# Performance work log

Measured on AMD Instinct MI355X. Metric: run time of the kernel, lower is better.

The kernel has to match this reference:

```python
import jax, jax.numpy as jnp
from jax import lax
import numpy as np


D_MODEL = 1024
BATCH = 8
SEQ = 4096
DEPTH = 4

GRID_W = 64
CTX_LEN = 256
MIXER_KINDS = ('rwkv7', 'rglru', 'natten')
RMS_EPS = 1e-6

RW_HEAD_DIM = 64
RW_HEADS = D_MODEL // RW_HEAD_DIM
RW_LORA = 64
RW_GN_EPS = 64e-5

LRU_WIDTH = 1408
LRU_BLOCKS = 16
LRU_BLOCK_DIM = LRU_WIDTH // LRU_BLOCKS
LRU_CONV = 4
LRU_C = 8.0

NA_HEAD_DIM = 64
NA_HEADS = D_MODEL // NA_HEAD_DIM
NA_WIDTH = NA_HEADS * NA_HEAD_DIM
WIN_H = 8
WIN_W = 16
ROPE_THETA = 10000.0


def rms_norm(x, g, eps=RMS_EPS):
    xf = x.astype(jnp.float32)
    xf = xf * lax.rsqrt(jnp.mean(xf * xf, axis=-1, keepdims=True) + eps)
    return xf.astype(x.dtype) * g


def centred_shift(h):
    prev = jnp.pad(h[:, :-1], ((0, 0), (1, 0), (0, 0)))
    nxt = jnp.pad(h[:, 1:], ((0, 0), (0, 1), (0, 0)))
    return 0.5 * (prev + nxt)


def rwkv7_project(h, p):
    B, T, D = h.shape
    heads = lambda t: t.reshape(B, T, RW_HEADS, RW_HEAD_DIM)
    xx = centred_shift(h) - h
    mu = p['mu']
    xr, xw, xk, xv, xa, xg = [h + xx * mu[j] for j in range(6)]
    w_in = p['w_in']
    r = heads(xr @ w_in[0])
    k = heads(xk @ w_in[1])
    v = heads(xv @ w_in[2])
    gate = jax.nn.silu(xg @ w_in[3])
    k_k = p['k_ka'][0].reshape(RW_HEADS, RW_HEAD_DIM)
    k_a = p['k_ka'][1].reshape(RW_HEADS, RW_HEAD_DIM)
    kkf = (k * k_k).astype(jnp.float32)
    kk = (kkf / jnp.maximum(jnp.sqrt(jnp.sum(kkf * kkf, -1, keepdims=True)), 1e-12)).astype(k.dtype)
    b0, down, up = p['lora_b0'], p['lora_down'], p['lora_up']
    decay, a, k_dir = [], [], []
    for d in range(2):
        w_log = -jax.nn.softplus(-(b0[d, 0] + jnp.tanh(xw @ down[d, 0]) @ up[d, 0])) - 0.5
        a_d = heads(jax.nn.sigmoid(b0[d, 1] + (xa @ down[d, 1]) @ up[d, 1]))
        decay.append(heads(jnp.exp(-jnp.exp(w_log))))
        a.append(a_d)
        k_dir.append(k * (1.0 + (a_d - 1.0) * k_a))
    return dict(r=r, v=v, kk=kk, decay=decay, a=a, k=k_dir, gate=gate)


def rwkv7_scan(proj, d, s0, reverse):
    def step(S, inp):
        r_t, w_t, k_t, kk_t, a_t, v_t = inp
        sa = jnp.einsum('bhvk,bhk->bhv', S, -kk_t)
        S = (S * w_t[:, :, None, :] + sa[..., None] * (kk_t * a_t)[:, :, None, :]
             + v_t[..., None] * k_t[:, :, None, :])
        return S, jnp.einsum('bhvk,bhk->bhv', S, r_t)
    xs = tuple(jnp.moveaxis(t, 1, 0) for t in
               (proj['r'], proj['decay'][d], proj['k'][d], proj['kk'], proj['a'][d], proj['v']))
    s_final, ys = lax.scan(step, s0, xs, reverse=reverse)
    return jnp.moveaxis(ys, 0, 1), s_final


def rwkv7_output(proj, y, p):
    B, T, H, Dh = y.shape
    yf = y.astype(jnp.float32)
    mean = jnp.mean(yf, -1, keepdims=True)
    var = jnp.mean(jnp.square(yf - mean), -1, keepdims=True)
    yn = ((yf - mean) * lax.rsqrt(var + RW_GN_EPS)).astype(y.dtype).reshape(B, T, H * Dh)
    yn = yn * p['gn'][0] + p['gn'][1]
    r, v, r_k = proj['r'], proj['v'], p['r_k']
    bonus = (jnp.sum(r * proj['k'][0] * r_k, -1, keepdims=True)
             + jnp.sum(r * proj['k'][1] * r_k, -1, keepdims=True)) * v
    return ((yn + bonus.reshape(B, T, H * Dh)) * proj['gate']) @ p['w_out']


def rwkv7_mixer(h_l, h_c, p, ctx_out):
    proj_c = rwkv7_project(h_c, p)
    proj_l = rwkv7_project(h_l, p)
    s0 = jnp.zeros((h_l.shape[0], RW_HEADS, RW_HEAD_DIM, RW_HEAD_DIM), h_l.dtype)
    ys_c, ys_l = [], []
    for d in range(2):
        rev = d == 1
        y_c, s_c = rwkv7_scan(proj_c, d, s0, rev)
        y_l, _ = rwkv7_scan(proj_l, d, s_c, rev)
        ys_c.append(y_c)
        ys_l.append(y_l)
    out_l = rwkv7_output(proj_l, ys_l[0] + ys_l[1], p)
    out_c = rwkv7_output(proj_c, ys_c[0] + ys_c[1], p) if ctx_out else None
    return out_l, out_c


def depthwise_conv_centred(x, w, b):
    T = x.shape[1]
    xp = jnp.pad(x, ((0, 0), (LRU_CONV // 2, LRU_CONV - 1 - LRU_CONV // 2), (0, 0)))
    out = b + xp[:, 0:T] * w[0]
    for j in range(1, LRU_CONV):
        out = out + xp[:, j:j + T] * w[j]
    return out


def block_diag(x, w, b):
    B, T, _ = x.shape
    xb = x.reshape(B, T, LRU_BLOCKS, LRU_BLOCK_DIM)
    return jnp.einsum('btnc,ncd->btnd', xb, w).reshape(B, T, LRU_WIDTH) + b


def rglru_coeffs(x, p, d):
    r = jax.nn.sigmoid(block_diag(x, p['gate_w'][d, 0], p['gate_b'][d, 0]))
    i = jax.nn.sigmoid(block_diag(x, p['gate_w'][d, 1], p['gate_b'][d, 1]))
    log_a = -LRU_C * r * jax.nn.softplus(-p['lam'][d])
    a = jnp.exp(log_a)
    b = jnp.sqrt(-jnp.expm1(2.0 * log_a)) * (i * x)
    return a, b


def linear_scan(a, b, h0, reverse):
    def combine(e1, e2):
        a1, b1 = e1
        a2, b2 = e2
        return a1 * a2, a2 * b1 + b2
    a_cum, b_cum = lax.associative_scan(combine, (a, b), axis=1, reverse=reverse)
    h = a_cum * h0[:, None, :] + b_cum
    final = h[:, 0] if reverse else h[:, -1]
    return h, final


def rglru_mixer(h_l, h_c, p, ctx_out):
    def pre(h):
        z = h @ p['w_in']
        xr, g = z[..., :LRU_WIDTH], z[..., LRU_WIDTH:]
        return depthwise_conv_centred(xr, p['conv_w'], p['conv_b']), jax.nn.silu(g)
    x_c, g_c = pre(h_c)
    x_l, g_l = pre(h_l)
    h0 = jnp.zeros((h_l.shape[0], LRU_WIDTH), h_l.dtype)
    hs_c, hs_l = [], []
    for d in range(2):
        rev = d == 1
        a, b = rglru_coeffs(x_c, p, d)
        hc, hc_final = linear_scan(a, b, h0, rev)
        a, b = rglru_coeffs(x_l, p, d)
        hl, _ = linear_scan(a, b, hc_final, rev)
        hs_c.append(hc)
        hs_l.append(hl)
    out_l = ((hs_l[0] + hs_l[1]) * g_l) @ p['w_out']
    out_c = ((hs_c[0] + hs_c[1]) * g_c) @ p['w_out'] if ctx_out else None
    return out_l, out_c


def axial_rope(x, row, col):
    half = x.shape[-1] // 2
    nfreq = half // 2
    inv = ROPE_THETA ** (-jnp.arange(nfreq, dtype=jnp.float32) / nfreq)
    def rot(xp, pos):
        ang = pos.astype(jnp.float32)[:, None] * inv
        cos = jnp.cos(ang)[None, :, None, :]
        sin = jnp.sin(ang)[None, :, None, :]
        x1, x2 = xp[..., :nfreq], xp[..., nfreq:]
        return jnp.concatenate([x1 * cos - x2 * sin, x1 * sin + x2 * cos], -1).astype(x.dtype)
    return jnp.concatenate([rot(x[..., :half], row), rot(x[..., half:], col)], -1)


def natten_mixer(h_l, h_c, p, ctx_out):
    B, T, _ = h_l.shape
    rows = T // GRID_W
    kh = min(WIN_H, rows)
    H, Dh = NA_HEADS, NA_HEAD_DIM
    scale = Dh ** -0.5

    def project(h):
        n = h.shape[1]
        q, k, v, g = jnp.split(h @ p['w_in'], 4, axis=-1)
        q = rms_norm(q.reshape(B, n, H, Dh), p['qk_g'][0])
        k = rms_norm(k.reshape(B, n, H, Dh), p['qk_g'][1])
        return q, k, v.reshape(B, n, H, Dh), jax.nn.silu(g)

    q_c, k_c, v_c, g_c = project(h_c)
    q_l, k_l, v_l, g_l = project(h_l)
    pos = jnp.arange(T)
    row, col = pos // GRID_W, pos % GRID_W
    q_rot = axial_rope(q_l, row, col)
    k_rot = axial_rope(k_l, row, col)
    to_rows = lambda t: jnp.moveaxis(t.reshape(B, rows, GRID_W, H, Dh), 1, 0)
    k_grid = k_rot.reshape(B, rows, GRID_W, H, Dh)
    v_grid = v_l.reshape(B, rows, GRID_W, H, Dh)

    cols = np.arange(GRID_W)
    c_start = np.clip(cols - WIN_W // 2, 0, GRID_W - WIN_W)
    col_ok = (cols[None, :] >= c_start[:, None]) & (cols[None, :] < c_start[:, None] + WIN_W)
    col_ok = jnp.asarray(col_ok)[:, None, :]
    dc_idx = np.clip(cols[None, :] - cols[:, None] + WIN_W - 1, 0, 2 * WIN_W - 2)
    n_band = kh * GRID_W

    def row_block(args):
        r, q_r, q_p = args
        start = jnp.clip(r - kh // 2, 0, rows - kh)
        k_band = lax.dynamic_slice_in_dim(k_grid, start, kh, axis=1)
        v_band = lax.dynamic_slice_in_dim(v_grid, start, kh, axis=1)
        s_band = jnp.einsum('bqhd,bikhd->bhqik', q_r, k_band).astype(jnp.float32) * scale
        dr_idx = start + jnp.arange(kh) - r + WIN_H - 1
        bias = p['rpb'][:, dr_idx[None, :, None], dc_idx[:, None, :]]
        s_band = jnp.where(col_ok, s_band + bias.astype(jnp.float32), -jnp.inf)
        s_band = s_band.reshape(B, H, GRID_W, n_band)
        s_ctx = jnp.einsum('bqhd,bchd->bhqc', q_p, k_c).astype(jnp.float32) * scale
        prob = jax.nn.softmax(jnp.concatenate([s_band, s_ctx], -1), axis=-1).astype(v_l.dtype)
        o = jnp.einsum('bhqj,bjhd->bqhd', prob[..., :n_band], v_band.reshape(B, n_band, H, Dh))
        return o + jnp.einsum('bhqc,bchd->bqhd', prob[..., n_band:], v_c)

    o = lax.map(row_block, (jnp.arange(rows), to_rows(q_rot), to_rows(q_l)))
    o = jnp.moveaxis(o, 0, 1).reshape(B, T, NA_WIDTH)
    out_l = (o * g_l) @ p['w_out']
    out_c = None
    if ctx_out:
        s = jnp.einsum('bqhd,bkhd->bhqk', q_c, k_c).astype(jnp.float32) * scale
        prob = jax.nn.softmax(s, axis=-1).astype(v_c.dtype)
        o_c = jnp.einsum('bhqk,bkhd->bqhd', prob, v_c).reshape(B, h_c.shape[1], NA_WIDTH)
        out_c = (o_c * g_c) @ p['w_out']
    return out_l, out_c


MIXERS = {'rwkv7': rwkv7_mixer, 'rglru': rglru_mixer, 'natten': natten_mixer}


def layer_forward(x, ctx, c_act, cctx_act, p, kind, ctx_out):
    mod_l = c_act @ p['ada_w'] + p['ada_b']
    mod_c = cctx_act @ p['ada_w'] + p['ada_b']
    shift_l, scale_l, gate_l = jnp.split(mod_l[:, None, :], 3, axis=-1)
    shift_c, scale_c, gate_c = jnp.split(mod_c, 3, axis=-1)
    h_l = rms_norm(x, p['norm_g']) * (1.0 + scale_l) + shift_l
    h_c = rms_norm(ctx, p['norm_g']) * (1.0 + scale_c) + shift_c
    y_l, y_c = MIXERS[kind](h_l, h_c, p, ctx_out)
    x = x + gate_l * y_l
    if ctx_out:
        ctx = ctx + gate_c * y_c
    return x, ctx


def _normal(key, shape, scale):
    return scale * jax.random.normal(key, shape, jnp.float32)


def _ada_params(ks, pre):
    return {
        pre + 'norm_g': 1.0 + _normal(ks[0], (D_MODEL,), 0.02),
# ... rest of the reference not shown
```

## Files before the change

kernel.hip:

```cpp
#include <hip/hip_runtime.h>
#include <hip/hip_cooperative_groups.h>
#include <cstdio>
#include <cstdint>
namespace cg = cooperative_groups;

#ifndef N_LAUNCH_MODE
#define N_LAUNCH_MODE 1
#endif

typedef unsigned short bf16_t;
typedef short bf16x8 __attribute__((ext_vector_type(8)));
typedef float f32x4 __attribute__((ext_vector_type(4)));
typedef float f32x16 __attribute__((ext_vector_type(16)));
typedef float f32x2 __attribute__((ext_vector_type(2)));
typedef unsigned u32x4 __attribute__((ext_vector_type(4)));
typedef unsigned u32x2 __attribute__((ext_vector_type(2)));

#define DEVI __device__ __forceinline__

constexpr int D = 1024, NB = 8, SEQ = 4096, CTX = 256;
constexpr int ML = NB * SEQ;
constexpr int MC = NB * CTX;
constexpr int MT = ML + MC;
constexpr int LW = 1408;
// ... 35 lines not shown
constexpr size_t OFF_HS0 = OFF_BIG;
constexpr size_t OFF_XR = OFF_BIG + SZ_LRU;
constexpr size_t OFF_GG = OFF_XR + SZ_LRU;
constexpr size_t OFF_HS1 = OFF_GG + SZ_LRU;
static_assert(OFF_HS1 + SZ_LRU <= WS_END, "lru overlay");
static_assert(WS_END <= (size_t)536870912, "ws");

struct Params {
  const float* in[45];
  float* out;
  char* ws;
  int ph_lo, ph_hi;
};

DEVI u32x4 mk4(unsigned a, unsigned b, unsigned c, unsigned d) { u32x4 r = {a, b, c, d}; return r; }
DEVI float bf_lo(unsigned u) { return __uint_as_float(u << 16); }
DEVI float bf_hi(unsigned u) { return __uint_as_float(u & 0xffff0000u); }
DEVI float bf2f(bf16_t h) { return __uint_as_float(((unsigned)h) << 16); }
DEVI unsigned pk_bf16(float lo, float hi) { unsigned r; asm("v_cvt_pk_bf16_f32 %0, %1, %2" : "=v"(r) : "v"(lo), "v"(hi)); return r; }
DEVI bf16_t f2bf(float f) { return (bf16_t)(pk_bf16(f, 0.f) & 0xffffu); }
DEVI float wave_sum(float v) {
#pragma unroll
  for (int o = 32; o; o >>= 1) v += __shfl_xor(v, o);
  return v;
}
DEVI float sigmoidf_(float x) { return __builtin_amdgcn_rcpf(1.f + __expf(-x)); }
DEVI float siluf_(float x) { return x * __builtin_amdgcn_rcpf(1.f + __expf(-x)); }
DEVI float softplusf_(float x) { return fmaxf(x, 0.f) + __logf(1.f + __expf(-fabsf(x))); }
DEVI f32x16 mfma32(u32x4 a, u32x4 b, f32x16 c) {
  return __builtin_amdgcn_mfma_f32_32x32x16_bf16(__builtin_bit_cast(bf16x8, a), __builtin_bit_cast(bf16x8, b), c, 0, 0, 0);
// ... 93 lines not shown
    bf16_t* wout = (bf16_t*)(p.ws + (l ? OFF_W3OUT : OFF_W0OUT));
    if (jj < 4) { t.src = p.in[ib + 3] + (size_t)jj * 1048576; t.K = 1024; t.N = 1024; t.dst = win + (size_t)jj * 1048576; t.ldd = 1024; }
    else if (jj < 8) { const int idx = jj - 4, d = idx >> 1, kind = idx & 1;
      t.src = p.in[ib + 6] + (size_t)idx * 65536; t.K = 1024; t.N = 64; t.dst = win + (size_t)(4096 + kind * 128 + d * 64) * 1024; t.ldd = 1024; }
    else if (jj < 12) { const int idx = jj - 8;
      t.src = p.in[ib + 7] + (size_t)idx * 65536; t.K = 64; t.N = 1024; t.dst = wup + (size_t)idx * 65536; t.ldd = 64; }
    else { t.src = p.in[ib + 11]; t.K = 1024; t.N = 1024; t.dst = wout; t.ldd = 1024; }
  } else if (j == 26) { t.src = p.in[19]; t.K = 1024; t.N = 2816; t.dst = (bf16_t*)(p.ws + OFF_W1IN); t.ldd = 1024; }
  else if (j == 27) { t.src = p.in[25]; t.K = 1408; t.N = 1024; t.dst = (bf16_t*)(p.ws + OFF_W1OUT); t.ldd = 1408; }
  else if (j == 28) { t.src = p.in[29]; t.K = 1024; t.N = 4096; t.dst = (bf16_t*)(p.ws + OFF_W2IN); t.ldd = 1024; }
  else { t.src = p.in[32]; t.K = 1024; t.N = 1024; t.dst = (bf16_t*)(p.ws + OFF_W2OUT); t.ldd = 1024; }
  return t;
}

__device__ __forceinline__ void phase0(const Params& p, char* lds) {
  const int tid = threadIdx.x;
  {
    bf16_t* wg = (bf16_t*)(p.ws + OFF_W1G);
    const float* gw = p.in[22];
    const int total = 16 * 4 * 96 * 96;
    for (int e = blockIdx.x * NTHR + tid; e < total; e += gridDim.x * NTHR) {
      const int k = e % 96, n = (e / 96) % 96, dg = (e / 9216) & 3, blk = e / 36864;
      float v = 0.f;
      if (k < 88 && n < 88) v = gw[((size_t)(dg * 16 + blk) * 88 + k) * 88 + n];
      wg[e] = f2bf(v);
    }
  }
  constexpr int N_MOD_ITEMS = 96;
  constexpr int N_TILES = 5152;
  float* act = (float*)lds;
  float* red = (float*)(lds + 36864);
// ... 72 lines not shown
  for (int i = 0; i < 4; ++i) {
    const int c = lane * 4 + 256 * i;
    const float4 gg = *(const float4*)(g + c);
    const float4 sh = *(const float4*)(mod + c);
    const float4 sc = *(const float4*)(mod + 1024 + c);
    h[i * 4 + 0] = x[i].x * rstd * gg.x * (1.f + sc.x) + sh.x;
    h[i * 4 + 1] = x[i].y * rstd * gg.y * (1.f + sc.y) + sh.y;
    h[i * 4 + 2] = x[i].z * rstd * gg.z * (1.f + sc.z) + sh.z;
    h[i * 4 + 3] = x[i].w * rstd * gg.w * (1.f + sc.w) + sh.w;
  }
}

template <bool WITH_HS>
__device__ __forceinline__ void norm_phase(const float* __restrict__ xl, const float* __restrict__ xc, const float* __restrict__ g,
                           const float* __restrict__ modL, bf16_t* __restrict__ H, bf16_t* __restrict__ HS) {
  const int lane = threadIdx.x & 63;
  const int gw = blockIdx.x * (NTHR / 64) + (threadIdx.x >> 6), nw = gridDim.x * (NTHR / 64);
  for (int row = gw; row < MT; row += nw) {
    const bool lat = row < ML;
    const float* xbase = lat ? xl + (size_t)row * 1024 : xc + (size_t)(row - ML) * 1024;
    const float* mod = modL + (lat ? (row >> 12) : 8) * 3072;
    float h[16];
    norm_row(xbase, g, mod, lane, h);
#pragma unroll
    for (int i = 0; i < 4; ++i) {
      u32x2 o; o.x = pk_bf16(h[i * 4], h[i * 4 + 1]); o.y = pk_bf16(h[i * 4 + 2], h[i * 4 + 3]);
      *(u32x2*)(H + (size_t)row * 1024 + lane * 4 + 256 * i) = o;
    }
    if (WITH_HS) {
      const int t = lat ? (row & 4095) : ((row - ML) & 255);
      const int T = lat ? 4096 : 256;
      float s[16];
// ... 39 lines not shown
  }
  DEVI u32x4 finish(const Regs& r, const float* sMu, int k) const {
    const float4 ma = *(const float4*)(sMu + k), mb = *(const float4*)(sMu + k + 4);
    u32x4 o;
    o.x = mix2(r.h.x, r.s.x, ma.x, ma.y); o.y = mix2(r.h.y, r.s.y, ma.z, ma.w);
    o.z = mix2(r.h.z, r.s.z, mb.x, mb.y); o.w = mix2(r.h.w, r.s.w, mb.z, mb.w);
    return o;
  }
};

template <class AL, class EP>
__device__ __forceinline__ void gemm_phase(char* lds, const bf16_t* __restrict__ Bt, int K, int mtiles, int ntiles, const AL al, const EP ep, int n_base = 0, bool reverse = false) {
  bf16_t* sA = (bf16_t*)lds;
  bf16_t* sB = (bf16_t*)(lds + 73728);
  float* sMu = (float*)(lds + 110592);
  const int tid = threadIdx.x, lane = tid & 63, wv = tid >> 6, wm = wv >> 1, wn = wv & 1;
  const int l31 = lane & 31, lh = lane >> 5;
  const int nk = K >> 6;
  const int ldrow = tid >> 3, ldk = (tid & 7) * 8;
  const int total = mtiles * ntiles;
  const int bid = reverse ? (int)(gridDim.x - 1 - blockIdx.x) : (int)blockIdx.x;
  const int nslots = gridDim.x >> 3, xcd = bid & 7, slot = bid >> 3;
  const int gm = 4 * ntiles;
  for (int chunk = xcd; chunk * nslots < total; chunk += 8) {
    const int tile = chunk * nslots + slot;
    if (tile >= total) break;
    const int grp = tile / gm, rem = tile - grp * gm;
    const int mt = grp * 4 + (rem & 3), nt = rem >> 2;
    const int m0 = mt * 256, n0 = n_base + nt * 128;
    __syncthreads();
    al.stage(sMu, n0);
// ... 60 lines not shown
        for (int q = 0; q < 4; ++q) {
          const int row = m0 + wm * 64 + mi * 32 + l31;
          const int col = n0 + wn * 64 + ni * 32 + 8 * q + 4 * lh;
          f32x4 v = {acc[mi][ni][4 * q], acc[mi][ni][4 * q + 1], acc[mi][ni][4 * q + 2], acc[mi][ni][4 * q + 3]};
          ep(row, col, v);
        }
  }
}


template <class AL, class EP>
__device__ __forceinline__ void gemm256_phase(char* lds, const bf16_t* __restrict__ Bt, int K, int mtiles, int ntiles, const AL al, const EP ep) {
  bf16_t* sA = (bf16_t*)lds;
  bf16_t* sB = (bf16_t*)(lds + 73728);
  float* sMu = (float*)(lds + 147456);
  const int tid = threadIdx.x, lane = tid & 63, wv = tid >> 6, wm = wv >> 1, wn = wv & 1;
  const int l31 = lane & 31, lh = lane >> 5;
  const int nk = K >> 6;
  const int ldrow = tid >> 3, ldk = (tid & 7) * 8;
  const int total = mtiles * ntiles;
  const int nslots = gridDim.x >> 3, xcd = blockIdx.x & 7, slot = blockIdx.x >> 3;
  const int gm = 4 * ntiles;
  for (int chunk = xcd; chunk * nslots < total; chunk += 8) {
    const int tile = chunk * nslots + slot;
    if (tile >= total) break;
    const int grp = tile / gm, rem = tile - grp * gm;
    const int mt = grp * 4 + (rem & 3), nt = rem >> 2;
    const int m0 = mt * 256, n0 = nt * 256;
    __syncthreads();
    al.stage(sMu, n0);
    f32x16 acc[2][4];
// ... 164 lines not shown
  saA = sum8(saA); saB = sum8(saB); yA = sum8(yA); yB = sum8(yB);
  upd8(SA, R, saA, R.vv[0]);
  upd8(SB, R, saB, R.vv[1]);
  if (wr) *(f32x2*)yout = (f32x2){yA + saA * R.cc[0] + R.vv[0] * R.cc[1], yB + saB * R.cc[0] + R.vv[1] * R.cc[1]};
}
DEVI float sum16(float v) { v = sum8(v); v += dpp_f<0x140>(v); return v; }

__device__ __forceinline__ void rwkv_scan_phase(char* lds, const bf16_t* __restrict__ R, const bf16_t* __restrict__ Kb, const bf16_t* __restrict__ V,
                                const bf16_t* __restrict__ WD, const bf16_t* __restrict__ AD, const bf16_t* __restrict__ Wup,
                                const float* __restrict__ b0, const float* __restrict__ k_ka, const float* __restrict__ r_k,
                                bf16_t* __restrict__ Y0, bf16_t* __restrict__ Y1, float* __restrict__ BON) {
  float* stepbuf = (float*)lds;
  float* wbuf = stepbuf + 2 * 16 * SSTR;
  float* abuf = wbuf + 1024;
  float* ybuf = abuf + 1024;
  const int tid = threadIdx.x, lane = tid & 63, wv = tid >> 6;
  constexpr int NCH = (256 + 4096) / 16;
  for (int chain = blockIdx.x; chain < 256; chain += gridDim.x) {
    const int d = chain & 1, h = (chain >> 1) & 15, b = chain >> 5;
    __syncthreads();
    if (wv < 4) {
      const int sp = lane & 7, row0 = wv * 16 + (lane >> 3) * 2;
      const bool wr = sp == 0;
      f32x2 SA[4], SB[4];
#pragma unroll
      for (int j = 0; j < 4; ++j) { SA[j] = (f32x2){0.f, 0.f}; SB[j] = (f32x2){0.f, 0.f}; }
      __syncthreads();
      __syncthreads();
      for (int c = 0; c < NCH; ++c) {
        const float* sb = stepbuf + (c & 1) * 16 * SSTR;
        float* yb = ybuf + (c & 1) * 1024 + row0;
// ... 107 lines not shown
        if (more) {
          stepB(c + 1, stepbuf + ((c + 1) & 1) * 16 * SSTR);
          if (c + 2 < NCH) issue(c + 2);
        }
        __builtin_amdgcn_sched_barrier(0);
        __syncthreads();
        __builtin_amdgcn_sched_barrier(0);
      }
      storeY(NCH - 1);
    }
  }
}

__device__ __forceinline__ void rwkv_post_phase(const bf16_t* __restrict__ Y0, const bf16_t* __restrict__ Y1, const bf16_t* __restrict__ V,
                                bf16_t* __restrict__ G, const float* __restrict__ BON, const float* __restrict__ gn, int nrows) {
  const int lane = threadIdx.x & 63;
  const int gw = blockIdx.x * (NTHR / 64) + (threadIdx.x >> 6), nw = gridDim.x * (NTHR / 64);
  const int head = lane >> 2, c0 = lane * 16;
  for (int row = gw; row < nrows; row += nw) {
    const size_t off = (size_t)row * 1024 + c0;
    float y[16], v[16], g[16];
#pragma unroll
    for (int i = 0; i < 2; ++i) {
      const u32x4 a0 = *(const u32x4*)(Y0 + off + 8 * i), a1 = *(const u32x4*)(Y1 + off + 8 * i);
      const u32x4 av = *(const u32x4*)(V + off + 8 * i), ag = *(const u32x4*)(G + off + 8 * i);
      y[8 * i + 0] = bf_lo(a0.x) + bf_lo(a1.x); y[8 * i + 1] = bf_hi(a0.x) + bf_hi(a1.x);
      y[8 * i + 2] = bf_lo(a0.y) + bf_lo(a1.y); y[8 * i + 3] = bf_hi(a0.y) + bf_hi(a1.y);
      y[8 * i + 4] = bf_lo(a0.z) + bf_lo(a1.z); y[8 * i + 5] = bf_hi(a0.z) + bf_hi(a1.z);
      y[8 * i + 6] = bf_lo(a0.w) + bf_lo(a1.w); y[8 * i + 7] = bf_hi(a0.w) + bf_hi(a1.w);
      v[8 * i + 0] = bf_lo(av.x); v[8 * i + 1] = bf_hi(av.x); v[8 * i + 2] = bf_lo(av.y); v[8 * i + 3] = bf_hi(av.y);
      v[8 * i + 4] = bf_lo(av.z); v[8 * i + 5] = bf_hi(av.z); v[8 * i + 6] = bf_lo(av.w); v[8 * i + 7] = bf_hi(av.w);
      g[8 * i + 0] = bf_lo(ag.x); g[8 * i + 1] = bf_hi(ag.x); g[8 * i + 2] = bf_lo(ag.y); g[8 * i + 3] = bf_hi(ag.y);
// ... 21 lines not shown
    *(u32x4*)(G + off + 8) = mk4(o[4], o[5], o[6], o[7]);
  }
}

__device__ __forceinline__ void rglru_phase(char* lds, const bf16_t* __restrict__ XR, const bf16_t* __restrict__ Wg, const float* __restrict__ conv_w,
                            const float* __restrict__ conv_b, const float* __restrict__ gate_b, const float* __restrict__ lam,
                            bf16_t* __restrict__ HS0, bf16_t* __restrict__ HS1) {
  bf16_t* xcT = (bf16_t*)lds;
  f32x2* AB = (f32x2*)(lds + 26624);
  bf16_t* raw = (bf16_t*)(lds + 26624);
  float* segP = (float*)(lds + 116736);
  float* segH = segP + 352;
  float* segC = segH + 352;
  bf16_t* wgs = (bf16_t*)(lds + 120960);
  float* cws = (float*)(lds + 160896);
  const int tid = threadIdx.x, lane = tid & 63, wv = tid >> 6;
  for (int chain = blockIdx.x; chain < 256; chain += gridDim.x) {
    const int d = chain & 1, blk = (chain >> 1) & 15, b = chain >> 5;
    bf16_t* HS = d ? HS1 : HS0;
    float carry = 0.f;
    __syncthreads();
    for (int q = tid; q < 2 * 96 * 12; q += NTHR) {
      const int g = q / 1152, rem = q - g * 1152, n = rem / 12, k8 = rem - n * 12;
      *(u32x4*)(wgs + (g * 96 + n) * 104 + k8 * 8) = *(const u32x4*)(Wg + ((size_t)((blk * 4 + d * 2 + g) * 96 + n)) * 96 + k8 * 8);
    }
    for (int e = tid; e < 5 * 88; e += NTHR) {
      const int j = e / 88, c = e - j * 88;
      cws[e] = j < 4 ? conv_w[j * LW + blk * 88 + c] : conv_b[blk * 88 + c];
    }
    for (int e = tid; e < 128 * 8; e += NTHR) xcT[(e >> 3) * 104 + 88 + (e & 7)] = 0;
    u32x4 pre[3];
// ... 105 lines not shown

__device__ __forceinline__ void lru_z_phase(const bf16_t* __restrict__ HS0, const bf16_t* __restrict__ HS1, bf16_t* __restrict__ GG) {
  const size_t n8 = (size_t)MT * LW / 8;
  for (size_t e = (size_t)blockIdx.x * NTHR + threadIdx.x; e < n8; e += (size_t)gridDim.x * NTHR) {
    const u32x4 a = *(const u32x4*)(HS0 + e * 8), b = *(const u32x4*)(HS1 + e * 8), g = *(const u32x4*)(GG + e * 8);
    u32x4 o;
    o.x = pk_bf16((bf_lo(a.x) + bf_lo(b.x)) * bf_lo(g.x), (bf_hi(a.x) + bf_hi(b.x)) * bf_hi(g.x));
    o.y = pk_bf16((bf_lo(a.y) + bf_lo(b.y)) * bf_lo(g.y), (bf_hi(a.y) + bf_hi(b.y)) * bf_hi(g.y));
    o.z = pk_bf16((bf_lo(a.z) + bf_lo(b.z)) * bf_lo(g.z), (bf_hi(a.z) + bf_hi(b.z)) * bf_hi(g.z));
    o.w = pk_bf16((bf_lo(a.w) + bf_lo(b.w)) * bf_lo(g.w), (bf_hi(a.w) + bf_hi(b.w)) * bf_hi(g.w));
    *(u32x4*)(GG + e * 8) = o;
  }
}

__device__ __forceinline__ void nat_qk_phase(bf16_t* __restrict__ Q, bf16_t* __restrict__ Kb, bf16_t* __restrict__ QR, const float* __restrict__ qk_g) {
  const int lane = threadIdx.x & 63;
  const int gw = blockIdx.x * (NTHR / 64) + (threadIdx.x >> 6), nw = gridDim.x * (NTHR / 64);
  const int qd = lane & 3;
  float gq[16], gk[16], inv[16];
#pragma unroll
  for (int i = 0; i < 16; ++i) { gq[i] = qk_g[qd * 16 + i]; gk[i] = qk_g[64 + qd * 16 + i]; inv[i] = exp2f(-(float)i * (13.287712379549449f / 16.f)); }
  for (int row = gw; row < MT; row += nw) {
    const bool lat = row < ML;
    const size_t off = (size_t)row * 1024 + lane * 16;
    float cs[16], sn[16];
    if (lat) {
      const int t = row & 4095;
      const float pos = (float)((qd >> 1) ? (t & 63) : (t >> 6));
#pragma unroll
      for (int i = 0; i < 16; ++i) {
        float rev = pos * inv[i] * 0.15915494309189535f;
        rev -= floorf(rev);
// ... 31 lines not shown
      }
      if (which == 0) {
        *(u32x4*)(Q + off) = mk4(pl[0], pl[1], pl[2], pl[3]);
        *(u32x4*)(Q + off + 8) = mk4(pl[4], pl[5], pl[6], pl[7]);
        if (lat) { *(u32x4*)(QR + off) = mk4(rt[0], rt[1], rt[2], rt[3]); *(u32x4*)(QR + off + 8) = mk4(rt[4], rt[5], rt[6], rt[7]); }
      } else {
        if (lat) { *(u32x4*)(Kb + off) = mk4(rt[0], rt[1], rt[2], rt[3]); *(u32x4*)(Kb + off + 8) = mk4(rt[4], rt[5], rt[6], rt[7]); }
        else { *(u32x4*)(Kb + off) = mk4(pl[0], pl[1], pl[2], pl[3]); *(u32x4*)(Kb + off + 8) = mk4(pl[4], pl[5], pl[6], pl[7]); }
      }
    }
  }
}

struct AttnState { f32x16 O[2][2]; float m[2], l[2]; };

template <bool BAND>
DEVI void attn_chunk(AttnState& st, const u32x4 (&qf)[2][4], const bf16_t* __restrict__ kbase, const bf16_t* __restrict__ vtbase, int vtT,
                     const float* __restrict__ rpbs, int brow, int half, int lane) {
  const int l31 = lane & 31, lh = lane >> 5;
  u32x4 kf[4];
#pragma unroll
  for (int ks = 0; ks < 4; ++ks) kf[ks] = *(const u32x4*)(kbase + (size_t)l31 * 1024 + ks * 16 + 8 * lh);
  constexpr float SC = 0.125f * 1.4426950408889634f;
  u32x4 pf[2][2];
#pragma unroll
  for (int qt = 0; qt < 2; ++qt) {
    f32x16 S;
#pragma unroll
    for (int r = 0; r < 16; ++r) S[r] = 0.f;
#pragma unroll
    for (int ks = 0; ks < 4; ++ks) S = mfma32(kf[ks], qf[qt][ks], S);
    float cmax = -INFINITY;
    if (BAND) {
      const int qc = qt * 32 + l31;
      const int cst = min(max(qc - 8, 0), 48);
#pragma unroll
      for (int r = 0; r < 16; ++r) {
        const int key = (r & 3) + 8 * (r >> 2) + 4 * lh;
        const int kc = half * 32 + key;
        const bool ok = (kc >= cst) && (kc < cst + 16);
        const int bi = ok ? (brow * 31 + kc - qc + 15) : 0;
        const float sv = S[r] * SC + rpbs[bi];
        S[r] = ok ? sv : -INFINITY;
        cmax = fmaxf(cmax, S[r]);
      }
    } else {
#pragma unroll
      for (int r = 0; r < 16; ++r) { S[r] *= SC; cmax = fmaxf(cmax, S[r]); }
    }
    cmax = fmaxf(cmax, __shfl_xor(cmax, 32));
    const float mnew = fmaxf(st.m[qt], cmax);
    const float alpha = exp2f(st.m[qt] - mnew);
    st.m[qt] = mnew;
    float ps = 0.f;
#pragma unroll
    for (int r = 0; r < 16; ++r) { S[r] = exp2f(S[r] - mnew); ps += S[r]; }
    st.l[qt] = st.l[qt] * alpha + ps;
#pragma unroll
    for (int dt = 0; dt < 2; ++dt)
#pragma unroll
      for (int r = 0; r < 16; ++r) st.O[qt][dt][r] *= alpha;
    pf[qt][0] = mk4(pk_bf16(S[0], S[1]), pk_bf16(S[2], S[3]), pk_bf16(S[4], S[5]), pk_bf16(S[6], S[7]));
    pf[qt][1] = mk4(pk_bf16(S[8], S[9]), pk_bf16(S[10], S[11]), pk_bf16(S[12], S[13]), pk_bf16(S[14], S[15]));
  }
#pragma unroll
  for (int dt = 0; dt < 2; ++dt)
#pragma unroll
    for (int s = 0; s < 2; ++s) {
      const bf16_t* vp = vtbase + (size_t)(dt * 32 + l31) * vtT + 16 * s + 4 * lh;
      const u32x2 lo = *(const u32x2*)vp, hi = *(const u32x2*)(vp + 8);
      const u32x4 vf = mk4(lo.x, lo.y, hi.x, hi.y);
      st.O[0][dt] = mfma32(vf, pf[0][s], st.O[0][dt]);
      st.O[1][dt] = mfma32(vf, pf[1][s], st.O[1][dt]);
    }
}

__device__ __forceinline__ void natten_phase(char* lds, const bf16_t* __restrict__ Q, const bf16_t* __restrict__ QR, const bf16_t* __restrict__ Kb,
                             const bf16_t* __restrict__ VT, bf16_t* __restrict__ G, const float* __restrict__ rpb) {
  float* rpbs = (float*)lds;
  __syncthreads();
  for (int e = threadIdx.x; e < 16 * 465; e += NTHR) rpbs[e] = rpb[e] * 1.4426950408889634f;
  __syncthreads();
  const int lane = threadIdx.x & 63, l31 = lane & 31, lh = lane >> 5;
  const int gw = blockIdx.x * (NTHR / 64) + (threadIdx.x >> 6), nw = gridDim.x * (NTHR / 64);
  const bf16_t* VTC = VT + (size_t)ML * 1024;
  for (int item = gw; item < 8192 + 512; item += nw) {
    const bool lat = item < 8192;
    int b, h, r = 0, qrow0;
    if (lat) { h = item & 15; r = (item >> 4) & 63; b = item >> 10; qrow0 = b * 4096 + r * 64; }
    else { const int it = item - 8192; h = it & 15; const int qt64 = (it >> 4) & 3; b = it >> 6; qrow0 = ML + b * 256 + qt64 * 64; }
    AttnState st;
#pragma unroll
    for (int a = 0; a < 2; ++a) { st.m[a] = -INFINITY; st.l[a] = 0.f;
#pragma unroll
      for (int c = 0; c < 2; ++c)
#pragma unroll
        for (int rr = 0; rr < 16; ++rr) st.O[a][c][rr] = 0.f; }
    u32x4 qf[2][4];
#pragma unroll
    for (int qt = 0; qt < 2; ++qt)
#pragma unroll
      for (int ks = 0; ks < 4; ++ks) qf[qt][ks] = *(const u32x4*)(Q + (size_t)(qrow0 + qt * 32 + l31) * 1024 + h * 64 + ks * 16 + 8 * lh);
    for (int kc = 0; kc < 8; ++kc) {
      const bf16_t* kbase = Kb + (size_t)(ML + b * 256 + kc * 32) * 1024 + h * 64;
      const bf16_t* vtb = VTC + (size_t)(b * 16 + h) * 64 * 256 + kc * 32;
      attn_chunk<false>(st, qf, kbase, vtb, 256, rpbs, 0, 0, lane);
    }
    if (lat) {
#pragma unroll
      for (int qt = 0; qt < 2; ++qt)
#pragma unroll
        for (int ks = 0; ks < 4; ++ks) qf[qt][ks] = *(const u32x4*)(QR + (size_t)(qrow0 + qt * 32 + l31) * 1024 + h * 64 + ks * 16 + 8 * lh);
      const int start = min(max(r - 4, 0), 56);
      for (int i = 0; i < 16; ++i) {
        const int kr = start + (i >> 1), half = i & 1;
        const bf16_t* kbase = Kb + (size_t)(b * 4096 + kr * 64 + half * 32) * 1024 + h * 64;
        const bf16_t* vtb = VT + (size_t)(b * 16 + h) * 64 * 4096 + kr * 64 + half * 32;
        attn_chunk<true>(st, qf, kbase, vtb, 4096, rpbs, h * 15 + (kr - r + 7), half, lane);
      }
    }
#pragma unroll
    for (int qt = 0; qt < 2; ++qt) {
      const float lt = st.l[qt] + __shfl_xor(st.l[qt], 32);
      const float inv = 1.f / lt;
      bf16_t* grow = G + (size_t)(qrow0 + qt * 32 + l31) * 1024 + h * 64;
#pragma unroll
      for (int dt = 0; dt < 2; ++dt)
#pragma unroll
        for (int q4 = 0; q4 < 4; ++q4) {
          bf16_t* gp = grow + dt * 32 + 8 * q4 + 4 * lh;
          const u32x2 gv = *(const u32x2*)gp;
          u32x2 o;
          o.x = pk_bf16(st.O[qt][dt][4 * q4] * inv * bf_lo(gv.x), st.O[qt][dt][4 * q4 + 1] * inv * bf_hi(gv.x));
          o.y = pk_bf16(st.O[qt][dt][4 * q4 + 2] * inv * bf_lo(gv.y), st.O[qt][dt][4 * q4 + 3] * inv * bf_hi(gv.y));
          *(u32x2*)gp = o;
        }
    }
  }
}

template <int ph>
__device__ __forceinline__ void run_phase(const Params& p, char* lds) {
  char* ws = p.ws;
  const float* MOD = (const float*)(ws + OFF_MOD);
  float* XC = (float*)(ws + OFF_XC);
  bf16_t* HB = (bf16_t*)(ws + OFF_HB);
  bf16_t* A0 = (bf16_t*)(ws + OFF_A0); bf16_t* A1 = (bf16_t*)(ws + OFF_A1); bf16_t* A2 = (bf16_t*)(ws + OFF_A2);
  bf16_t* A3 = (bf16_t*)(ws + OFF_A3); bf16_t* A4 = (bf16_t*)(ws + OFF_A4);
  bf16_t* WD = (bf16_t*)(ws + OFF_WD); bf16_t* AD = (bf16_t*)(ws + OFF_AD);
  float* BON = (float*)(ws + OFF_BON);
  if (ph == 0) { phase0(p, lds); return; }
  constexpr int layer = (ph - 1) / 5, sub = (ph - 1) % 5;
  const float* modL = MOD + (size_t)layer * 9 * 3072;
  const float* xl_cur = layer == 0 ? p.in[0] : p.out;
  const float* xc_cur = layer == 0 ? p.in[2] : XC;
  if (layer == 0 || layer == 3) {
    const int ib = layer ? 33 : 4;
// ... 4 lines not shown
    else if (sub == 1) { ALMix al{HB, A4, p.in[ib + 4]}; EpRwkvIn ep{A0, A1, A2, A3, WD, AD}; gemm256_phase(lds, WIN, 1024, MT / 256, 16, al, ep); gemm_phase(lds, WIN, 1024, MT / 256, 2, al, ep, 4096, true); }
    else if (sub == 2) rwkv_scan_phase(lds, A0, A1, A2, WD, AD, WUP, p.in[ib + 5], p.in[ib + 8], p.in[ib + 9], HB, A4, BON);
    else if (sub == 3) rwkv_post_phase(HB, A4, A2, A3, BON, p.in[ib + 10], layer == 3 ? ML : MT);
    else { ALPlain al{A3, 1024}; EpRes ep{xl_cur, xc_cur, p.out, XC, modL}; gemm256_phase(lds, WOUT, 1024, (layer == 3 ? ML : MT) / 256, 4, al, ep); }
  } else if (layer == 1) {
    bf16_t* HS0 = (bf16_t*)(ws + OFF_HS0); bf16_t* XR = (bf16_t*)(ws + OFF_XR); bf16_t* GG = (bf16_t*)(ws + OFF_GG); bf16_t* HS1 = (bf16_t*)(ws + OFF_HS1);
    if (sub == 0) norm_phase<false>(xl_cur, xc_cur, p.in[16], modL, HB, nullptr);
    else if (sub == 1) { ALPlain al{HB, 1024}; EpLruIn ep{XR, GG}; gemm256_phase(lds, (const bf16_t*)(ws + OFF_W1IN), 1024, MT / 256, 11, al, ep); }
    else if (sub == 2) rglru_phase(lds, XR, (const bf16_t*)(ws + OFF_W1G), p.in[20], p.in[21], p.in[23], p.in[24], HS0, HS1);
    else if (sub == 3) lru_z_phase(HS0, HS1, GG);
    else { ALPlain al{GG, LW}; EpRes ep{xl_cur, xc_cur, p.out, XC, modL}; gemm256_phase(lds, (const bf16_t*)(ws + OFF_W1OUT), LW, MT / 256, 4, al, ep); }
  } else {
    if (sub == 0) norm_phase<false>(xl_cur, xc_cur, p.in[26], modL, HB, nullptr);
    else if (sub == 1) { ALPlain al{HB, 1024}; EpNatIn ep{A0, A1, A2, A3}; gemm256_phase(lds, (const bf16_t*)(ws + OFF_W2IN), 1024, MT / 256, 16, al, ep); }
    else if (sub == 2) nat_qk_phase(A0, A1, A4, p.in[30]);
    else if (sub == 3) natten_phase(lds, A0, A4, A1, A2, A3, p.in[31]);
    else { ALPlain al{A3, 1024}; EpRes ep{xl_cur, xc_cur, p.out, XC, modL}; gemm256_phase(lds, (const bf16_t*)(ws + OFF_W2OUT), 1024, MT / 256, 4, al, ep); }
  }
}

__global__ void __launch_bounds__(NTHR) mega_kernel(Params p) {
  __shared__ __attribute__((aligned(16))) char lds[LDS_BYTES];
  __shared__ u32x4 xb_words;
  cg::grid_group grid = cg::this_grid();
  if (threadIdx.x == 0) xb_words = (u32x4){0u, 0u, 0u, 0u};
  __syncthreads();
  const XcdBarrier xb = xcd_barrier_post((unsigned*)(p.ws + OFF_BAR), (volatile LAS unsigned*)&xb_words);
#define PHASE(k) if (p.ph_lo <= k && k < p.ph_hi) { for (int rep = 0; rep < REP[k]; ++rep) { run_phase<k>(p, lds); if (rep + 1 < REP[k] || k + 1 < p.ph_hi) { if (k == 0) grid.sync(); else xcd_barrier(xb); } } }
  PHASE(0) PHASE(1) PHASE(2) PHASE(3) PHASE(4) PHASE(5) PHASE(6) PHASE(7) PHASE(8) PHASE(9) PHASE(10)
  PHASE(11) PHASE(12) PHASE(13) PHASE(14) PHASE(15) PHASE(16) PHASE(17) PHASE(18) PHASE(19) PHASE(20)
#undef PHASE
}

extern "C" void kernel_launch(void* const* d_in, const int* in_sizes, int n_in, void* d_out, int out_size, void* d_ws, size_t ws_size,
                              hipStream_t stream) {
  static int grid_blocks = 0;
  if (!grid_blocks) {
    int dev = 0, cus = 0, per_cu = 0;
    hipGetDevice(&dev);
    hipDeviceGetAttribute(&cus, hipDeviceAttributeMultiprocessorCount, dev);
    hipOccupancyMaxActiveBlocksPerMultiprocessor(&per_cu, mega_kernel, NTHR, 0);
    if (per_cu < 1) { fprintf(stderr, "occupancy query returned %d\n", per_cu); per_cu = 1; }
    if (per_cu > 1) per_cu = 1;
// ... 21 lines not shown
```

Before: 6.539 ms.

## Restructure neighborhood attention loop with LDS-staged Q, early V loads and XCD-local work mapping

The natten phase now stages Q fragments in LDS instead of registers and merges the context and banded loops into one chunk loop. V fragments are loaded before the score computation so they overlap it. Work items are remapped so each XCD handles a fixed set of (batch, head) pairs, and the output rescale is skipped when no row max grew. It also adds an opaque threadIdx wrapper to limit compiler rematerialisation, and a last_rep flag that writes natten output to a scratch buffer on non-final repetitions. The intent is lower register pressure, better L2 locality and less ALU work, at the cost of extra LDS traffic for Q.

```diff
diff --git a/kernel.hip b/kernel.hip
--- a/kernel.hip
+++ b/kernel.hip
@@ -73,6 +73,7 @@
 };
 
 DEVI u32x4 mk4(unsigned a, unsigned b, unsigned c, unsigned d) { u32x4 r = {a, b, c, d}; return r; }
+DEVI int opaque_tid() { int t = threadIdx.x; asm volatile("" : "+v"(t)); return t; }
 DEVI float bf_lo(unsigned u) { return __uint_as_float(u << 16); }
 DEVI float bf_hi(unsigned u) { return __uint_as_float(u & 0xffff0000u); }
 DEVI float bf2f(bf16_t h) { return __uint_as_float(((unsigned)h) << 16); }
@@ -196,7 +197,7 @@
 }
 
 __device__ __forceinline__ void phase0(const Params& p, char* lds) {
-  const int tid = threadIdx.x;
+  const int tid = opaque_tid();
   {
     bf16_t* wg = (bf16_t*)(p.ws + OFF_W1G);
     const float* gw = p.in[22];
@@ -299,8 +300,9 @@
 template <bool WITH_HS>
 __device__ __forceinline__ void norm_phase(const float* __restrict__ xl, const float* __restrict__ xc, const float* __restrict__ g,
                            const float* __restrict__ modL, bf16_t* __restrict__ H, bf16_t* __restrict__ HS) {
-  const int lane = threadIdx.x & 63;
-  const int gw = blockIdx.x * (NTHR / 64) + (threadIdx.x >> 6), nw = gridDim.x * (NTHR / 64);
+  const int tidx = opaque_tid();
+  const int lane = tidx & 63;
+  const int gw = blockIdx.x * (NTHR / 64) + (tidx >> 6), nw = gridDim.x * (NTHR / 64);
   for (int row = gw; row < MT; row += nw) {
     const bool lat = row < ML;
     const float* xbase = lat ? xl + (size_t)row * 1024 : xc + (size_t)(row - ML) * 1024;
@@ -370,7 +372,7 @@
   bf16_t* sA = (bf16_t*)lds;
   bf16_t* sB = (bf16_t*)(lds + 73728);
   float* sMu = (float*)(lds + 110592);
-  const int tid = threadIdx.x, lane = tid & 63, wv = tid >> 6, wm = wv >> 1, wn = wv & 1;
+  const int tid = opaque_tid(), lane = tid & 63, wv = tid >> 6, wm = wv >> 1, wn = wv & 1;
   const int l31 = lane & 31, lh = lane >> 5;
   const int nk = K >> 6;
   const int ldrow = tid >> 3, ldk = (tid & 7) * 8;
@@ -461,7 +463,7 @@
   bf16_t* sA = (bf16_t*)lds;
   bf16_t* sB = (bf16_t*)(lds + 73728);
   float* sMu = (float*)(lds + 147456);
-  const int tid = threadIdx.x, lane = tid & 63, wv = tid >> 6, wm = wv >> 1, wn = wv & 1;
+  const int tid = opaque_tid(), lane = tid & 63, wv = tid >> 6, wm = wv >> 1, wn = wv & 1;
   const int l31 = lane & 31, lh = lane >> 5;
   const int nk = K >> 6;
   const int ldrow = tid >> 3, ldk = (tid & 7) * 8;
@@ -656,7 +658,7 @@
   float* wbuf = stepbuf + 2 * 16 * SSTR;
   float* abuf = wbuf + 1024;
   float* ybuf = abuf + 1024;
-  const int tid = threadIdx.x, lane = tid & 63, wv = tid >> 6;
+  const int tid = opaque_tid(), lane = tid & 63, wv = tid >> 6;
   constexpr int NCH = (256 + 4096) / 16;
   for (int chain = blockIdx.x; chain < 256; chain += gridDim.x) {
     const int d = chain & 1, h = (chain >> 1) & 15, b = chain >> 5;
@@ -794,8 +796,9 @@
 
 __device__ __forceinline__ void rwkv_post_phase(const bf16_t* __restrict__ Y0, const bf16_t* __restrict__ Y1, const bf16_t* __restrict__ V,
                                 bf16_t* __restrict__ G, const float* __restrict__ BON, const float* __restrict__ gn, int nrows) {
-  const int lane = threadIdx.x & 63;
-  const int gw = blockIdx.x * (NTHR / 64) + (threadIdx.x >> 6), nw = gridDim.x * (NTHR / 64);
+  const int tidx = opaque_tid();
+  const int lane = tidx & 63;
+  const int gw = blockIdx.x * (NTHR / 64) + (tidx >> 6), nw = gridDim.x * (NTHR / 64);
   const int head = lane >> 2, c0 = lane * 16;
   for (int row = gw; row < nrows; row += nw) {
     const size_t off = (size_t)row * 1024 + c0;
@@ -847,7 +850,7 @@
   float* segC = segH + 352;
   bf16_t* wgs = (bf16_t*)(lds + 120960);
   float* cws = (float*)(lds + 160896);
-  const int tid = threadIdx.x, lane = tid & 63, wv = tid >> 6;
+  const int tid = opaque_tid(), lane = tid & 63, wv = tid >> 6;
   for (int chain = blockIdx.x; chain < 256; chain += gridDim.x) {
     const int d = chain & 1, blk = (chain >> 1) & 15, b = chain >> 5;
     bf16_t* HS = d ? HS1 : HS0;
@@ -983,8 +986,9 @@
 }
 
 __device__ __forceinline__ void nat_qk_phase(bf16_t* __restrict__ Q, bf16_t* __restrict__ Kb, bf16_t* __restrict__ QR, const float* __restrict__ qk_g) {
-  const int lane = threadIdx.x & 63;
-  const int gw = blockIdx.x * (NTHR / 64) + (threadIdx.x >> 6), nw = gridDim.x * (NTHR / 64);
+  const int tidx = opaque_tid();
+  const int lane = tidx & 63;
+  const int gw = blockIdx.x * (NTHR / 64) + (tidx >> 6), nw = gridDim.x * (NTHR / 64);
   const int qd = lane & 3;
   float gq[16], gk[16], inv[16];
 #pragma unroll
@@ -1046,13 +1050,27 @@
 
 struct AttnState { f32x16 O[2][2]; float m[2], l[2]; };
 
-template <bool BAND>
-DEVI void attn_chunk(AttnState& st, const u32x4 (&qf)[2][4], const bf16_t* __restrict__ kbase, const bf16_t* __restrict__ vtbase, int vtT,
-                     const float* __restrict__ rpbs, int brow, int half, int lane) {
+DEVI void attn_load_k(u32x4 (&kf)[4], const bf16_t* __restrict__ kbase, int lane) {
+  const int l31 = lane & 31, lh = lane >> 5;
+#pragma unroll
+  for (int ks = 0; ks < 4; ++ks) kf[ks] = *(const u32x4*)(kbase + (size_t)l31 * 1024 + ks * 16 + 8 * lh);
+}
+
+DEVI void attn_compute(AttnState& st, const u32x4* qs, const bf16_t* __restrict__ kbase, const bf16_t* __restrict__ vtbase, int vtT,
+                       const float* __restrict__ rpbs, bool band, int brow, int half, int lane) {
   const int l31 = lane & 31, lh = lane >> 5;
   u32x4 kf[4];
-#pragma unroll
-  for (int ks = 0; ks < 4; ++ks) kf[ks] = *(const u32x4*)(kbase + (size_t)l31 * 1024 + ks * 16 + 8 * lh);
+  attn_load_k(kf, kbase, lane);
+  u32x4 vf[4];
+#pragma unroll
+  for (int dt = 0; dt < 2; ++dt)
+#pragma unroll
+    for (int s = 0; s < 2; ++s) {
+      const bf16_t* vp = vtbase + (size_t)(dt * 32 + l31) * vtT + 16 * s + 4 * lh;
+      const u32x2 lo = *(const u32x2*)vp, hi = *(const u32x2*)(vp + 8);
+      vf[dt * 2 + s] = mk4(lo.x, lo.y, hi.x, hi.y);
+    }
+  __builtin_amdgcn_sched_barrier(0);
   constexpr float SC = 0.125f * 1.4426950408889634f;
   u32x4 pf[2][2];
 #pragma unroll
@@ -1061,9 +1079,9 @@
 #pragma unroll
     for (int r = 0; r < 16; ++r) S[r] = 0.f;
 #pragma unroll
-    for (int ks = 0; ks < 4; ++ks) S = mfma32(kf[ks], qf[qt][ks], S);
+    for (int ks = 0; ks < 4; ++ks) S = mfma32(kf[ks], qs[(qt * 4 + ks) * 64], S);
     float cmax = -INFINITY;
-    if (BAND) {
+    if (band) {
       const int qc = qt * 32 + l31;
       const int cst = min(max(qc - 8, 0), 48);
 #pragma unroll
@@ -1082,16 +1100,19 @@
     }
     cmax = fmaxf(cmax, __shfl_xor(cmax, 32));
     const float mnew = fmaxf(st.m[qt], cmax);
-    const float alpha = exp2f(st.m[qt] - mnew);
+    const float alpha = __builtin_amdgcn_exp2f(st.m[qt] - mnew);
+    const bool grew = mnew > st.m[qt];
     st.m[qt] = mnew;
     float ps = 0.f;
 #pragma unroll
-    for (int r = 0; r < 16; ++r) { S[r] = exp2f(S[r] - mnew); ps += S[r]; }
+    for (int r = 0; r < 16; ++r) { S[r] = __builtin_amdgcn_exp2f(S[r] - mnew); ps += S[r]; }
     st.l[qt] = st.l[qt] * alpha + ps;
-#pragma unroll
-    for (int dt = 0; dt < 2; ++dt)
-#pragma unroll
-      for (int r = 0; r < 16; ++r) st.O[qt][dt][r] *= alpha;
+    if (__any(grew)) {
+#pragma unroll
+      for (int dt = 0; dt < 2; ++dt)
+#pragma unroll
+        for (int r = 0; r < 16; ++r) st.O[qt][dt][r] *= alpha;
+    }
     pf[qt][0] = mk4(pk_bf16(S[0], S[1]), pk_bf16(S[2], S[3]), pk_bf16(S[4], S[5]), pk_bf16(S[6], S[7]));
     pf[qt][1] = mk4(pk_bf16(S[8], S[9]), pk_bf16(S[10], S[11]), pk_bf16(S[12], S[13]), pk_bf16(S[14], S[15]));
   }
@@ -1099,28 +1120,30 @@
   for (int dt = 0; dt < 2; ++dt)
 #pragma unroll
     for (int s = 0; s < 2; ++s) {
-      const bf16_t* vp = vtbase + (size_t)(dt * 32 + l31) * vtT + 16 * s + 4 * lh;
-      const u32x2 lo = *(const u32x2*)vp, hi = *(const u32x2*)(vp + 8);
-      const u32x4 vf = mk4(lo.x, lo.y, hi.x, hi.y);
-      st.O[0][dt] = mfma32(vf, pf[0][s], st.O[0][dt]);
-      st.O[1][dt] = mfma32(vf, pf[1][s], st.O[1][dt]);
+      st.O[0][dt] = mfma32(vf[dt * 2 + s], pf[0][s], st.O[0][dt]);
+      st.O[1][dt] = mfma32(vf[dt * 2 + s], pf[1][s], st.O[1][dt]);
     }
 }
 
 __device__ __forceinline__ void natten_phase(char* lds, const bf16_t* __restrict__ Q, const bf16_t* __restrict__ QR, const bf16_t* __restrict__ Kb,
-                             const bf16_t* __restrict__ VT, bf16_t* __restrict__ G, const float* __restrict__ rpb) {
+                             const bf16_t* __restrict__ VT, bf16_t* __restrict__ G, const float* __restrict__ rpb, bf16_t* __restrict__ Zd) {
   float* rpbs = (float*)lds;
   __syncthreads();
   for (int e = threadIdx.x; e < 16 * 465; e += NTHR) rpbs[e] = rpb[e] * 1.4426950408889634f;
   __syncthreads();
-  const int lane = threadIdx.x & 63, l31 = lane & 31, lh = lane >> 5;
-  const int gw = blockIdx.x * (NTHR / 64) + (threadIdx.x >> 6), nw = gridDim.x * (NTHR / 64);
+  const int tidx = opaque_tid();
+  const int lane = tidx & 63, l31 = lane & 31, lh = lane >> 5;
+  const int gw = blockIdx.x * (NTHR / 64) + (tidx >> 6), nw = gridDim.x * (NTHR / 64);
   const bf16_t* VTC = VT + (size_t)ML * 1024;
-  for (int item = gw; item < 8192 + 512; item += nw) {
-    const bool lat = item < 8192;
+  u32x4* qs = (u32x4*)(lds + 32768) + (tidx >> 6) * 512 + lane;
+  const int xcd = blockIdx.x & 7, wx = (blockIdx.x >> 3) * (NTHR / 64) + (tidx >> 6), nwx = (gridDim.x >> 3) * (NTHR / 64);
+  for (int i = wx; i < 1024 + 64; i += nwx) {
+    const bool lat = i < 1024;
     int b, h, r = 0, qrow0;
-    if (lat) { h = item & 15; r = (item >> 4) & 63; b = item >> 10; qrow0 = b * 4096 + r * 64; }
-    else { const int it = item - 8192; h = it & 15; const int qt64 = (it >> 4) & 3; b = it >> 6; qrow0 = ML + b * 256 + qt64 * 64; }
+    if (lat) { const int pair = xcd * 16 + (i >> 6); r = i & 63; b = pair >> 4; h = pair & 15; qrow0 = b * 4096 + r * 64; }
+    else { const int it = i - 1024; const int pair = xcd * 16 + (it >> 2); const int qt64 = it & 3; b = pair >> 4; h = pair & 15; qrow0 = ML + b * 256 + qt64 * 64; }
+    const int start = min(max(r - 4, 0), 56);
+    const int nchunks = lat ? 24 : 8;
     AttnState st;
 #pragma unroll
     for (int a = 0; a < 2; ++a) { st.m[a] = -INFINITY; st.l[a] = 0.f;
@@ -1128,27 +1151,26 @@
       for (int c = 0; c < 2; ++c)
 #pragma unroll
         for (int rr = 0; rr < 16; ++rr) st.O[a][c][rr] = 0.f; }
-    u32x4 qf[2][4];
 #pragma unroll
     for (int qt = 0; qt < 2; ++qt)
 #pragma unroll
-      for (int ks = 0; ks < 4; ++ks) qf[qt][ks] = *(const u32x4*)(Q + (size_t)(qrow0 + qt * 32 + l31) * 1024 + h * 64 + ks * 16 + 8 * lh);
-    for (int kc = 0; kc < 8; ++kc) {
-      const bf16_t* kbase = Kb + (size_t)(ML + b * 256 + kc * 32) * 1024 + h * 64;
-      const bf16_t* vtb = VTC + (size_t)(b * 16 + h) * 64 * 256 + kc * 32;
-      attn_chunk<false>(st, qf, kbase, vtb, 256, rpbs, 0, 0, lane);
-    }
-    if (lat) {
-#pragma unroll
-      for (int qt = 0; qt < 2; ++qt)
-#pragma unroll
-        for (int ks = 0; ks < 4; ++ks) qf[qt][ks] = *(const u32x4*)(QR + (size_t)(qrow0 + qt * 32 + l31) * 1024 + h * 64 + ks * 16 + 8 * lh);
-      const int start = min(max(r - 4, 0), 56);
-      for (int i = 0; i < 16; ++i) {
-        const int kr = start + (i >> 1), half = i & 1;
+      for (int ks = 0; ks < 4; ++ks) qs[(qt * 4 + ks) * 64] = *(const u32x4*)(Q + (size_t)(qrow0 + qt * 32 + l31) * 1024 + h * 64 + ks * 16 + 8 * lh);
+    for (int j = 0; j < nchunks; ++j) {
+      if (j == 8) {
+#pragma unroll
+        for (int qt = 0; qt < 2; ++qt)
+#pragma unroll
+          for (int ks = 0; ks < 4; ++ks) qs[(qt * 4 + ks) * 64] = *(const u32x4*)(QR + (size_t)(qrow0 + qt * 32 + l31) * 1024 + h * 64 + ks * 16 + 8 * lh);
+      }
+      if (j < 8) {
+        const bf16_t* kbase = Kb + (size_t)(ML + b * 256 + j * 32) * 1024 + h * 64;
+        const bf16_t* vtb = VTC + (size_t)(b * 16 + h) * 64 * 256 + j * 32;
+        attn_compute(st, qs, kbase, vtb, 256, rpbs, false, 0, 0, lane);
+      } else {
+        const int ii = j - 8, kr = start + (ii >> 1), half = ii & 1;
         const bf16_t* kbase = Kb + (size_t)(b * 4096 + kr * 64 + half * 32) * 1024 + h * 64;
         const bf16_t* vtb = VT + (size_t)(b * 16 + h) * 64 * 4096 + kr * 64 + half * 32;
-        attn_chunk<true>(st, qf, kbase, vtb, 4096, rpbs, h * 15 + (kr - r + 7), half, lane);
+        attn_compute(st, qs, kbase, vtb, 4096, rpbs, true, h * 15 + (kr - r + 7), half, lane);
       }
     }
 #pragma unroll
@@ -1161,18 +1183,19 @@
 #pragma unroll
         for (int q4 = 0; q4 < 4; ++q4) {
           bf16_t* gp = grow + dt * 32 + 8 * q4 + 4 * lh;
+          bf16_t* zp = Zd + (gp - G);
           const u32x2 gv = *(const u32x2*)gp;
           u32x2 o;
           o.x = pk_bf16(st.O[qt][dt][4 * q4] * inv * bf_lo(gv.x), st.O[qt][dt][4 * q4 + 1] * inv * bf_hi(gv.x));
           o.y = pk_bf16(st.O[qt][dt][4 * q4 + 2] * inv * bf_lo(gv.y), st.O[qt][dt][4 * q4 + 3] * inv * bf_hi(gv.y));
-          *(u32x2*)gp = o;
+          *(u32x2*)zp = o;
         }
     }
   }
 }
 
 template <int ph>
-__device__ __forceinline__ void run_phase(const Params& p, char* lds) {
+__device__ __forceinline__ void run_phase(const Params& p, char* lds, bool last_rep) {
   char* ws = p.ws;
   const float* MOD = (const float*)(ws + OFF_MOD);
   float* XC = (float*)(ws + OFF_XC);
@@ -1207,7 +1230,7 @@
     if (sub == 0) norm_phase<false>(xl_cur, xc_cur, p.in[26], modL, HB, nullptr);
     else if (sub == 1) { ALPlain al{HB, 1024}; EpNatIn ep{A0, A1, A2, A3}; gemm256_phase(lds, (const bf16_t*)(ws + OFF_W2IN), 1024, MT / 256, 16, al, ep); }
     else if (sub == 2) nat_qk_phase(A0, A1, A4, p.in[30]);
-    else if (sub == 3) natten_phase(lds, A0, A4, A1, A2, A3, p.in[31]);
+    else if (sub == 3) natten_phase(lds, A0, A4, A1, A2, A3, p.in[31], last_rep ? A3 : HB);
     else { ALPlain al{A3, 1024}; EpRes ep{xl_cur, xc_cur, p.out, XC, modL}; gemm256_phase(lds, (const bf16_t*)(ws + OFF_W2OUT), 1024, MT / 256, 4, al, ep); }
   }
 }
@@ -1219,7 +1242,7 @@
   if (threadIdx.x == 0) xb_words = (u32x4){0u, 0u, 0u, 0u};
   __syncthreads();
   const XcdBarrier xb = xcd_barrier_post((unsigned*)(p.ws + OFF_BAR), (volatile LAS unsigned*)&xb_words);
-#define PHASE(k) if (p.ph_lo <= k && k < p.ph_hi) { for (int rep = 0; rep < REP[k]; ++rep) { run_phase<k>(p, lds); if (rep + 1 < REP[k] || k + 1 < p.ph_hi) { if (k == 0) grid.sync(); else xcd_barrier(xb); } } }
+#define PHASE(k) if (p.ph_lo <= k && k < p.ph_hi) { for (int rep = 0; rep < REP[k]; ++rep) { run_phase<k>(p, lds, rep + 1 == REP[k]); if (rep + 1 < REP[k] || k + 1 < p.ph_hi) { if (k == 0) grid.sync(); else xcd_barrier(xb); } } }
   PHASE(0) PHASE(1) PHASE(2) PHASE(3) PHASE(4) PHASE(5) PHASE(6) PHASE(7) PHASE(8) PHASE(9) PHASE(10)
   PHASE(11) PHASE(12) PHASE(13) PHASE(14) PHASE(15) PHASE(16) PHASE(17) PHASE(18) PHASE(19) PHASE(20)
 #undef PHASE
```

New measurement: 6.484 ms. Within noise of the previous version (-0.8%).
